# Performance work log

Hardware: AMD Instinct MI355X
Metric: run time of the kernel (lower is better)

Reference implementation:

```python
import jax, jax.numpy as jnp
from jax import lax

D_MODEL = 1024
BATCH = 16
SEQ = 4096
DEPTH = 1
DEC_BATCH = 128
DEC_SEQ = 1
PAST_LEN = 8192

HEAD_DIM = 64
HEADS_PER_GROUP = 4
DIL_GROUPS = ((128, 1), (512, 4), (2048, 16))
N_HEADS_A = HEADS_PER_GROUP * len(DIL_GROUPS)
D_ATTN = N_HEADS_A * HEAD_DIM
D_GMLP = 512
GMLP_GROUPS = 4
GMLP_GROUP_DIM = D_GMLP // GMLP_GROUPS
CHUNK = 128
D_FF = 2816
N_ADA = 9
EPS = 1e-6
IN_SPLITS = (D_ATTN, 2 * D_ATTN, 3 * D_ATTN, 3 * D_ATTN + D_GMLP, 3 * D_ATTN + 2 * D_GMLP,
             3 * D_ATTN + 2 * D_GMLP + D_MODEL)
D_IN = 3 * D_ATTN + 2 * D_GMLP + 2 * D_MODEL


def rms_norm(x, g):
    xf = x.astype(jnp.float32)
    r = lax.rsqrt(jnp.mean(xf * xf, axis=-1, keepdims=True) + EPS)
    return (xf * r).astype(x.dtype) * g


def layer_norm(x, g, b):
    xf = x.astype(jnp.float32)
    mu = jnp.mean(xf, axis=-1, keepdims=True)
    var = jnp.mean(jnp.square(xf - mu), axis=-1, keepdims=True)
    return ((xf - mu) * lax.rsqrt(var + EPS)).astype(x.dtype) * g + b


def swiglu(h, w_up, w_down):
    a, b = jnp.split(h @ w_up, 2, axis=-1)
    return (jax.nn.silu(a) * b) @ w_down


def dilated_attn_prompt(q, k, v, window, dil):
    B, S, H, dh = q.shape
    nk = window // dil
    span = nk * dil
    s_pad = -(-S // span) * span
    nb = s_pad // span

    def to_blocks(t):
        t = jnp.pad(t, ((0, 0), (0, s_pad - S), (0, 0), (0, 0)))
        return t.reshape(B, nb, nk, dil, H, dh).transpose(0, 3, 4, 1, 2, 5)

    def with_prev(t):
        prev = jnp.pad(t, ((0, 0), (0, 0), (0, 0), (1, 0), (0, 0), (0, 0)))[:, :, :, :-1]
        return jnp.concatenate([prev, t], axis=4)

    qb = to_blocks(q)
    k2 = with_prev(to_blocks(k))
    v2 = with_prev(to_blocks(v))
    s = jnp.einsum("brhnid,brhnjd->brhnij", qb, k2,
                   preferred_element_type=jnp.float32) * (dh ** -0.5)
    i = jnp.arange(nk)[:, None]
    j = jnp.arange(2 * nk)[None, :]
    band = (j >= i) & (j <= i + nk)
    not_before_start = (jnp.arange(nb) > 0)[:, None, None] | (j >= nk)[None]
    mask = band[None] & not_before_start
    s = jnp.where(mask, s, -jnp.inf)
    lse = jax.nn.logsumexp(s, axis=-1)
    p = jnp.exp(s - lse[..., None]).astype(v.dtype)
    o = jnp.einsum("brhnij,brhnjd->brhnid", p, v2)
    o = o.transpose(0, 3, 4, 1, 2, 5).reshape(B, s_pad, H, dh)[:, :S]
    lse = lse.transpose(0, 3, 4, 1, 2).reshape(B, s_pad, H)[:, :S]
    return o, lse


def dilated_attn_sample(q, k_all, v_all, window, dil):
    Bd, T, H, dh = q.shape
    L = k_all.shape[1] - T
    nk = window // dil
    idx = (L + jnp.arange(T))[:, None] - dil * jnp.arange(nk + 1)[None, :]
    valid = idx >= 0
    idx = jnp.maximum(idx, 0)
    kg = k_all[:, idx]
    vg = v_all[:, idx]
    s = jnp.einsum("bthd,btkhd->bthk", q, kg,
                   preferred_element_type=jnp.float32) * (dh ** -0.5)
    s = jnp.where(valid[None, :, None, :], s, -jnp.inf)
    lse = jax.nn.logsumexp(s, axis=-1)
    p = jnp.exp(s - lse[..., None]).astype(v_all.dtype)
    o = jnp.einsum("bthk,btkhd->bthd", p, vg)
    return o, lse


def token_mix(h, caches, w_in, w_ba, w_bb, w_o, v_ln_g, v_ln_b, w_s, b_s):
    B, T, _ = h.shape
    proj = h @ w_in
    q, k, v, u, vb, ga, gb = jnp.split(proj, IN_SPLITS, axis=-1)
    shp = (B, T, N_HEADS_A, HEAD_DIM)
    q, k, v = q.reshape(shp), k.reshape(shp), v.reshape(shp)

    outs, lses, kv_states = [], [], []
    for g, (win, dil) in enumerate(DIL_GROUPS):
        sl = slice(g * HEADS_PER_GROUP, (g + 1) * HEADS_PER_GROUP)
        kv_new = jnp.stack([k[:, :, sl], v[:, :, sl]], axis=2)
        if caches is None:
            kv_all = kv_new
            o, lse = dilated_attn_prompt(q[:, :, sl], k[:, :, sl], v[:, :, sl], win, dil)
        else:
            kv_all = jnp.concatenate([caches[g], kv_new], axis=1)
            o, lse = dilated_attn_sample(q[:, :, sl], kv_all[:, :, 0], kv_all[:, :, 1], win, dil)
        kv_states.append(kv_all[:, kv_all.shape[1] - min(win, kv_all.shape[1]):])
        outs.append(o)
        lses.append(lse)
    wts = jax.nn.softmax(jnp.stack(lses, axis=0), axis=0)
    attn = (jnp.stack(outs, axis=0) * wts[..., None].astype(h.dtype))
    attn = attn.transpose(1, 2, 0, 3, 4).reshape(B, T, D_ATTN)

    vn = layer_norm(vb, v_ln_g, v_ln_b)
    ws = w_s * jnp.tril(jnp.ones((CHUNK, CHUNK), w_s.dtype))
    if caches is None:
        vc = vn.reshape(B, T // CHUNK, CHUNK, GMLP_GROUPS, GMLP_GROUP_DIM)
        mixed = jnp.einsum("gij,bcjgd->bcigd", ws, vc) + b_s.T[None, None, :, :, None]
        v_state = vn[:, T - CHUNK:]
    else:
        vc = vn.reshape(B, T, GMLP_GROUPS, GMLP_GROUP_DIM)
        mixed = jnp.einsum("gij,bjgd->bigd", ws[:, :T, :T], vc) + b_s[:, :T].T[None, :, :, None]
        v_state = vn
    gm = u * mixed.reshape(B, T, D_GMLP)

    merged = jax.nn.sigmoid(ga) * (attn @ w_ba) + jax.nn.sigmoid(gb) * (gm @ w_bb)
    return merged @ w_o, (kv_states[0], kv_states[1], kv_states[2], v_state)


def decoder_layer(x, c, caches, ada_w, ada_b, norm_g, ffn1_up, ffn1_down, w_in, w_ba, w_bb, w_o,
                  v_ln_g, v_ln_b, w_s, b_s, ffn2_up, ffn2_down):
    B = c.shape[0]
    mod = (jax.nn.silu(c) @ ada_w + ada_b).reshape(B, N_ADA, D_MODEL)[:, None]

    def pre(i, t):
        return rms_norm(t, norm_g[i]) * (1 + mod[:, :, 3 * i + 1]) + mod[:, :, 3 * i]

    x = x + 0.5 * mod[:, :, 2] * swiglu(pre(0, x), ffn1_up, ffn1_down)
    y, states = token_mix(pre(1, x), caches, w_in, w_ba, w_bb, w_o, v_ln_g, v_ln_b, w_s, b_s)
    x = x + mod[:, :, 5] * y
    x = x + 0.5 * mod[:, :, 8] * swiglu(pre(2, x), ffn2_up, ffn2_down)
    return x, states


def setup_inputs(seed: int = 0) -> dict:
    key = jax.random.key(seed)
    ks = jax.random.split(key, 24)
    f32 = jnp.float32

    def nrm(k, shape, scale):
        return jax.random.normal(k, shape, f32) * scale

    lens = [min(w, PAST_LEN) for w, _ in DIL_GROUPS]
    return {
        "x_prompt": nrm(ks[0], (BATCH, SEQ, D_MODEL), 1.0),
        "x_sample": nrm(ks[1], (DEC_BATCH, DEC_SEQ, D_MODEL), 1.0),
        "c_prompt": nrm(ks[2], (BATCH, D_MODEL), 1.0),
        "c_sample": nrm(ks[3], (DEC_BATCH, D_MODEL), 1.0),
        "cache_kv_g0": nrm(ks[4], (DEPTH, DEC_BATCH, lens[0], 2, HEADS_PER_GROUP, HEAD_DIM), 1.0),
        "cache_kv_g1": nrm(ks[5], (DEPTH, DEC_BATCH, lens[1], 2, HEADS_PER_GROUP, HEAD_DIM), 1.0),
        "cache_kv_g2": nrm(ks[6], (DEPTH, DEC_BATCH, lens[2], 2, HEADS_PER_GROUP, HEAD_DIM), 1.0),
        "ada_w": nrm(ks[7], (DEPTH, D_MODEL, N_ADA * D_MODEL), 0.5 * D_MODEL ** -0.5),
        "ada_b": nrm(ks[8], (DEPTH, N_ADA * D_MODEL), 0.02),
        "norm_g": 1.0 + nrm(ks[9], (DEPTH, 3, D_MODEL), 0.02),
        "ffn1_up": nrm(ks[10], (DEPTH, D_MODEL, 2 * D_FF), D_MODEL ** -0.5),
        "ffn1_down": nrm(ks[11], (DEPTH, D_FF, D_MODEL), D_FF ** -0.5),
        "w_in": nrm(ks[12], (DEPTH, D_MODEL, D_IN), D_MODEL ** -0.5),
        "w_branch_a": nrm(ks[13], (DEPTH, D_ATTN, D_MODEL), D_ATTN ** -0.5),
        "w_branch_b": nrm(ks[14], (DEPTH, D_GMLP, D_MODEL), D_GMLP ** -0.5),
        "w_out": nrm(ks[15], (DEPTH, D_MODEL, D_MODEL), D_MODEL ** -0.5),
        "v_ln_g": 1.0 + nrm(ks[16], (DEPTH, D_GMLP), 0.02),
        "v_ln_b": nrm(ks[17], (DEPTH, D_GMLP), 0.02),
        "w_spatial": nrm(ks[18], (DEPTH, GMLP_GROUPS, CHUNK, CHUNK), CHUNK ** -0.5),
        "b_spatial": 1.0 + nrm(ks[19], (DEPTH, GMLP_GROUPS, CHUNK), 0.02),
        "ffn2_up": nrm(ks[20], (DEPTH, D_MODEL, 2 * D_FF), D_MODEL ** -0.5),
        "ffn2_down": nrm(ks[21], (DEPTH, D_FF, D_MODEL), D_FF ** -0.5),
        "final_g": 1.0 + nrm(ks[22], (D_MODEL,), 0.02),
    }


def reference(x_prompt, x_sample, c_prompt, c_sample, cache_kv_g0, cache_kv_g1, cache_kv_g2,
              ada_w, ada_b, norm_g, ffn1_up, ffn1_down, w_in, w_branch_a, w_branch_b, w_out,
              v_ln_g, v_ln_b, w_spatial, b_spatial, ffn2_up, ffn2_down, final_g):
    hp, hs = x_prompt, x_sample
    st_p, st_s = [], []
    for l in range(DEPTH):
        weights = (ada_w[l], ada_b[l], norm_g[l], ffn1_up[l], ffn1_down[l], w_in[l], w_branch_a[l],
                   w_branch_b[l], w_out[l], v_ln_g[l], v_ln_b[l], w_spatial[l], b_spatial[l],
                   ffn2_up[l], ffn2_down[l])
        hp, sp = decoder_layer(hp, c_prompt, None, *weights)
        hs, ss = decoder_layer(hs, c_sample, (cache_kv_g0[l], cache_kv_g1[l], cache_kv_g2[l]), *weights)
        st_p.append(sp)
        st_s.append(ss)
    y_prompt = rms_norm(hp, final_g)
    y_sample = rms_norm(hs, final_g)
    kv_g0_prompt = jnp.stack([s[0] for s in st_p])
    kv_g1_prompt = jnp.stack([s[1] for s in st_p])
    kv_g2_prompt = jnp.stack([s[2] for s in st_p])
    vrows_prompt = jnp.stack([s[3] for s in st_p])
    kv_g0_sample = jnp.stack([s[0] for s in st_s])
    kv_g1_sample = jnp.stack([s[1] for s in st_s])
    kv_g2_sample = jnp.stack([s[2] for s in st_s])
    vrows_sample = jnp.stack([s[3] for s in st_s])
    return (y_prompt, y_sample, kv_g0_prompt, kv_g1_prompt, kv_g2_prompt, vrows_prompt,
            kv_g0_sample, kv_g1_sample, kv_g2_sample, vrows_sample)
```

## Files before the change

kernel.hip:

```cpp
#include <hip/hip_runtime.h>
#include <cstdio>
#include <cstdint>

#define LAS __attribute__((address_space(3)))
#define GAS __attribute__((address_space(1)))
typedef unsigned short bf16_t;
typedef short bf16x8 __attribute__((ext_vector_type(8)));
typedef short s16x4 __attribute__((ext_vector_type(4)));
typedef float f32x4 __attribute__((ext_vector_type(4)));
typedef float f32x2 __attribute__((ext_vector_type(2)));
typedef float f32x16 __attribute__((ext_vector_type(16)));
typedef unsigned u32x4 __attribute__((ext_vector_type(4)));
typedef unsigned u32x2 __attribute__((ext_vector_type(2)));
typedef GAS unsigned gu32;

#ifndef SIMPLE_GEMM
#define SIMPLE_GEMM 0
#endif

constexpr int D = 1024, NB = 16, SEQ = 4096, MP = NB * SEQ  , DB = 128  , MPAD = MP + 256;
constexpr int FF = 2816, DIN = 5376, DATT = 768, DG = 512, KAG = DATT + DG  , NADA = 9 * D;
constexpr int NMOD = NB + DB;
constexpr float EPS = 1e-6f;
constexpr size_t O_YP = 0, O_YS = 67108864, O_KV0P = 67239936, O_KV1P = 68288512, O_KV2P = 72482816, O_VRP = 89260032,
// ... 291 lines not shown
#undef PG8_SA
#undef PG8_SB
#undef PG8_STAGE
#undef PG8_LDA
#undef PG8_LDB
#undef PG8_MMA
#undef PG8_WAIT_V
#undef PG8_WAIT_L
#undef PG8_BAR
#undef PG8_SCHED
}
}

constexpr int NWAVES = 8;
constexpr int NPH = 15;
#ifndef MK_N_LAUNCHES
#define MK_N_LAUNCHES 1
#endif
constexpr int N_LAUNCHES = MK_N_LAUNCHES;
static_assert(N_LAUNCHES == 1 || N_LAUNCHES == NPH, "MK_N_LAUNCHES is 1 or NPH");

constexpr size_t MiB = 1u << 20;
constexpr size_t WS_CTL = 0, CTL_ZERO_BYTES = 1 * MiB;
constexpr size_t WS_W1U = 2 * MiB, WS_W1D = 13 * MiB, WS_WIN = 19 * MiB, WS_WAB = 30 * MiB, WS_WO = 33 * MiB, WS_W2U = 35 * MiB, WS_W2D = 46 * MiB, WS_ADAW = 52 * MiB;
constexpr size_t WS_AADA = 70 * MiB;
constexpr size_t WS_MOD = 71 * MiB;
constexpr size_t WS_WSP = 77 * MiB;
constexpr size_t WS_XS = 78 * MiB;
constexpr size_t WS_PROJS = 79 * MiB;
constexpr size_t WS_LSE = 82 * MiB;
constexpr size_t WS_XN = 96 * MiB;
constexpr size_t WS_H = 226 * MiB;
constexpr size_t WS_QKV = 226 * MiB;
constexpr size_t WS_U = 514 * MiB;
constexpr size_t WS_VB = 580 * MiB;
// ... 91 lines not shown
    for (int o = 1; o < 64; o <<= 1) v += __shfl_xor(v, o);
    return v;
}
__device__ __forceinline__ float wave_max(float v) {
#pragma unroll
    for (int o = 1; o < 64; o <<= 1) v = fmaxf(v, __shfl_xor(v, o));
    return v;
}
__device__ __forceinline__ unsigned offb(unsigned row, unsigned ch) { return 256u * row + 16u * (ch ^ (((row & 3u) << 2) | ((row >> 2) & 3u))); }
typedef short v4i16_t __attribute__((ext_vector_type(4)));
__device__ __forceinline__ s16x4 tr_read(LAS unsigned char* p) { return __builtin_bit_cast(s16x4, __builtin_amdgcn_ds_read_tr16_b64_v4i16((LAS v4i16_t*)p)); }
__device__ __forceinline__ int crow(int reg, int h) { return (reg & 3) + 8 * (reg >> 2) + 4 * h; }
#define MFMA32(a, b, c) __builtin_amdgcn_mfma_f32_32x32x16_bf16((a), (b), (c), 0, 0, 0)
#define MFMA16(a, b, c) __builtin_amdgcn_mfma_f32_16x16x32_bf16((a), (b), (c), 0, 0, 0)

struct Args { const float* in[23]; float* out; unsigned char* ws; int ph_lo, ph_hi; };

__device__ __forceinline__ void p0_transpose_item(const float* W, int K, int N, bf16_t* WT, int ldt, int koff, int mode, LAS float* scr, int item, int lane) {
    const int nblk = N / 32, kb = item / nblk, nb = item % nblk, k0 = 64 * kb, n0 = 32 * nb;
#pragma unroll 8
    for (int i = 0; i < 32; ++i) { const int kk = 2 * i + (lane >> 5); scr[kk * 33 + (lane & 31)] = W[(size_t)(k0 + kk) * N + n0 + (lane & 31)]; }
    LDS_WAIT(); asm volatile("" ::: "memory");
    int rbase = n0;
    if (mode == 1) { const int j = n0 >= FF ? n0 - FF : n0; rbase = 256 * (j >> 7) + (j & 127) + (n0 >= FF ? 128 : 0); }
    const int c = lane & 7;
#pragma unroll
    for (int j = 0; j < 4; ++j) { const int n = (lane >> 3) + 8 * j; const LAS float* s = scr + (8 * c) * 33 + n;
        u32x4 o; o.x = cvt_pk_bf16(s[0 * 33], s[1 * 33]); o.y = cvt_pk_bf16(s[2 * 33], s[3 * 33]); o.z = cvt_pk_bf16(s[4 * 33], s[5 * 33]); o.w = cvt_pk_bf16(s[6 * 33], s[7 * 33]);
        *(u32x4*)(WT + (size_t)(rbase + n) * ldt + koff + k0 + 8 * c) = o; }
    LDS_WAIT(); asm volatile("" ::: "memory");
}
// ... 49 lines not shown
        const bool smp = blk >= MP / 32;
        const int nrows = smp ? 1 : 32;
        const float* src = smp ? XSmp + (size_t)(blk - MP / 32) * D : Y + (size_t)blk * 32 * D;
        float* dst = smp ? YS + (size_t)(blk - MP / 32) * D : Y + (size_t)blk * 32 * D;
        for (int rr = 0; rr < nrows; ++rr) {
            f32x4 v[4]; float ss = 0.f;
#pragma unroll
            for (int j = 0; j < 4; ++j) { v[j] = *(const f32x4*)(src + (size_t)rr * D + 4 * lane + 256 * j); ss += (v[j][0] * v[j][0] + v[j][1] * v[j][1]) + (v[j][2] * v[j][2] + v[j][3] * v[j][3]); }
            const float r = __builtin_amdgcn_rsqf(wave_sum(ss) * (1.0f / D) + EPS);
#pragma unroll
            for (int j = 0; j < 4; ++j) *(f32x4*)(dst + (size_t)rr * D + 4 * lane + 256 * j) = v[j] * r * cg[j];
        }
    }
}

__device__ __forceinline__ void attn_prompt_unit(LAS unsigned char* lds, const bf16_t* QKV, bf16_t* AG, float* LSE, int unit, int tid, int wave, int lane) {
    const int hp = unit & 1, rn = (unit >> 1) & 31, gb = unit >> 6, g = gb % 3, b = gb / 3;
    const int dsh = 2 * g, dil = 1 << dsh, r = rn & (dil - 1), n = rn >> dsh;
    const size_t tok0 = (size_t)b * SEQ + r;
    const int head0 = 4 * g + 2 * hp;
    LAS unsigned char* Kimg = lds; LAS unsigned char* Vimg = lds + 65536;
    const int jj_lo = (n == 0) ? 128 : 0;
#pragma unroll
    for (int it = 0; it < 8; ++it) {
        const int cid = it * 512 + tid, row = cid >> 4, ch = cid & 15;
        if (row >= jj_lo) {
            const size_t tok = tok0 + ((size_t)((n - 1) * 128 + row) << dsh);
            const bf16_t* src = QKV + tok * 2304 + head0 * 64 + ch * 8;
            const u32x4 kv = *(const u32x4*)(src + DATT), vv = *(const u32x4*)(src + 2 * DATT);
            *(LAS u32x4*)(Kimg + offb(row, ch)) = kv; *(LAS u32x4*)(Vimg + offb(row, ch)) = vv;
        }
    }
    const int hsel = wave >> 2, qsub = wave & 3, ql = lane & 31, h = lane >> 5;
    const size_t tokq = tok0 + ((size_t)(n * 128 + 32 * qsub + ql) << dsh);
    bf16x8 qf[4];
    { const bf16_t* qp = QKV + tokq * 2304 + (head0 + hsel) * 64 + 8 * h;
#pragma unroll
      for (int dc = 0; dc < 4; ++dc) qf[dc] = *(const bf16x8*)(qp + 16 * dc); }
    __syncthreads();
    f32x16 S[5];
    float mx = -INFINITY;
#pragma unroll
    for (int tt = 0; tt < 5; ++tt) {
        const int jt = qsub + tt;
        const bool tv = !(n == 0 && jt < 4);
        f32x16 s;
#pragma unroll
        for (int i = 0; i < 16; ++i) s[i] = 0.f;
        if (tv) {
#pragma unroll
            for (int dc = 0; dc < 4; ++dc) { const bf16x8 kf = *(const LAS bf16x8*)(Kimg + offb(32 * jt + ql, hsel * 8 + 2 * dc + h)); s = MFMA32(kf, qf[dc], s); }
        }
#pragma unroll
        for (int i = 0; i < 16; ++i) { const int kr = crow(i, h); bool ok = tv; if (tt == 0) ok = ok && (kr >= ql); if (tt == 4) ok = ok && (kr <= ql); s[i] = ok ? s[i] : -INFINITY; mx = fmaxf(mx, s[i]); }
        S[tt] = s;
    }
    mx = fmaxf(mx, __shfl_xor(mx, 32));
    const float cs = 0.125f * 1.44269504089f, mc = mx * cs;
    float l = 0.f;
#pragma unroll
    for (int tt = 0; tt < 5; ++tt)
#pragma unroll
        for (int i = 0; i < 16; ++i) { const float p = __builtin_amdgcn_exp2f(S[tt][i] * cs - mc); S[tt][i] = p; l += p; }
    l += __shfl_xor(l, 32);
    f32x16 o0, o1;
#pragma unroll
    for (int i = 0; i < 16; ++i) { o0[i] = 0.f; o1[i] = 0.f; }
    const int q4 = (lane & 15) >> 2, p4 = lane & 3, blk = (lane >> 4) & 1;
#pragma unroll
    for (int tt = 0; tt < 5; ++tt) {
        const int jt = qsub + tt;
        if (!(n == 0 && jt < 4)) {
#pragma unroll
            for (int s = 0; s < 2; ++s) {
                u32x4 pw;
                pw.x = cvt_pk_bf16(S[tt][8 * s + 0], S[tt][8 * s + 1]); pw.y = cvt_pk_bf16(S[tt][8 * s + 2], S[tt][8 * s + 3]);
                pw.z = cvt_pk_bf16(S[tt][8 * s + 4], S[tt][8 * s + 5]); pw.w = cvt_pk_bf16(S[tt][8 * s + 6], S[tt][8 * s + 7]);
                const bf16x8 pf = __builtin_bit_cast(bf16x8, pw);
                const int row0 = 32 * jt + 16 * s + 4 * h + q4;
#pragma unroll
                for (int c = 0; c < 2; ++c) {
                    const int chv = hsel * 8 + 4 * c + 2 * blk + (p4 >> 1);
                    const s16x4 lo = tr_read(Vimg + offb(row0, chv) + 8 * (p4 & 1)), hi = tr_read(Vimg + offb(row0 + 8, chv) + 8 * (p4 & 1));
                    const bf16x8 vf = __builtin_shufflevector(lo, hi, 0, 1, 2, 3, 4, 5, 6, 7);
                    if (c == 0) o0 = MFMA32(vf, pf, o0); else o1 = MFMA32(vf, pf, o1);
                }
            }
        }
    }
    const float inv = 1.0f / l;
    bf16_t* op = AG + tokq * KAG + (head0 + hsel) * 64 + 4 * h;
#pragma unroll
    for (int gq = 0; gq < 4; ++gq) {
        u32x2 w0, w1;
        w0.x = cvt_pk_bf16(o0[4 * gq] * inv, o0[4 * gq + 1] * inv); w0.y = cvt_pk_bf16(o0[4 * gq + 2] * inv, o0[4 * gq + 3] * inv);
        w1.x = cvt_pk_bf16(o1[4 * gq] * inv, o1[4 * gq + 1] * inv); w1.y = cvt_pk_bf16(o1[4 * gq + 2] * inv, o1[4 * gq + 3] * inv);
        *(u32x2*)(op + 8 * gq) = w0; *(u32x2*)(op + 32 + 8 * gq) = w1;
    }
    if (h == 0) LSE[tokq * 12 + head0 + hsel] = mx * 0.125f + __logf(l);
    __syncthreads();
}

__device__ __forceinline__ void gmlp_unit(LAS unsigned char* lds, const bf16_t* VB, const bf16_t* U, const bf16_t* WSP, const float* bsp, const float* lng, const float* lnb, bf16_t* AG, float* out,
                                          int unit, int wave, int lane) {
    const int b = unit >> 5, c = unit & 31;
    const size_t tokb = (size_t)b * SEQ + c * 128;
    {
        const f32x4 g0 = *(const f32x4*)(lng + 8 * lane), g1 = *(const f32x4*)(lng + 8 * lane + 4), b0 = *(const f32x4*)(lnb + 8 * lane), b1 = *(const f32x4*)(lnb + 8 * lane + 4);
        LAS unsigned char* img = lds + (lane >> 4) * 32768;
#pragma unroll 4
        for (int jr = 0; jr < 16; ++jr) {
            const int j = 16 * wave + jr;
            const u32x4 x = *(const u32x4*)(VB + (tokb + j) * DG + 8 * lane);
            f32x4 v0, v1; v0[0] = bflo(x.x); v0[1] = bfhi(x.x); v0[2] = bflo(x.y); v0[3] = bfhi(x.y); v1[0] = bflo(x.z); v1[1] = bfhi(x.z); v1[2] = bflo(x.w); v1[3] = bfhi(x.w);
            const float mean = wave_sum((v0[0] + v0[1]) + (v0[2] + v0[3]) + (v1[0] + v1[1]) + (v1[2] + v1[3])) * (1.0f / DG);
            v0 = v0 - mean; v1 = v1 - mean;
            const float var = wave_sum((v0[0] * v0[0] + v0[1] * v0[1]) + (v0[2] * v0[2] + v0[3] * v0[3]) + (v1[0] * v1[0] + v1[1] * v1[1]) + (v1[2] * v1[2] + v1[3] * v1[3])) * (1.0f / DG);
            const float rstd = __builtin_amdgcn_rsqf(var + EPS);
            v0 = v0 * rstd * g0 + b0; v1 = v1 * rstd * g1 + b1;
            if (c == 31) { float* vo = out + O_VRP + ((size_t)b * 128 + j) * DG + 8 * lane; *(f32x4*)vo = v0; *(f32x4*)(vo + 4) = v1; }
            u32x4 w; w.x = cvt_pk_bf16(v0[0], v0[1]); w.y = cvt_pk_bf16(v0[2], v0[3]); w.z = cvt_pk_bf16(v1[0], v1[1]); w.w = cvt_pk_bf16(v1[2], v1[3]);
            *(LAS u32x4*)(img + offb(j, lane & 15)) = w;
        }
    }
    __syncthreads();
    const int grp = wave >> 1, ql = lane & 31, h = lane >> 5, q4 = (lane & 15) >> 2, p4 = lane & 3, blk = (lane >> 4) & 1;
    LAS unsigned char* img = lds + grp * 32768;
    const bf16_t* wg = WSP + (size_t)grp * 128 * 128 + 8 * h;
#pragma unroll 1
    for (int cc = 0; cc < 2; ++cc) {
        const int c32 = (wave & 1) * 2 + cc;
        f32x16 acc[4];
#pragma unroll
        for (int it = 0; it < 4; ++it)
#pragma unroll
            for (int i = 0; i < 16; ++i) acc[it][i] = 0.f;
        const int chv = 4 * c32 + 2 * blk + (p4 >> 1);
#pragma unroll
        for (int s = 0; s < 8; ++s) {
            const int row0 = 16 * s + 8 * h + q4;
            const s16x4 lo = tr_read(img + offb(row0, chv) + 8 * (p4 & 1)), hi = tr_read(img + offb(row0 + 4, chv) + 8 * (p4 & 1));
            const bf16x8 af = __builtin_shufflevector(lo, hi, 0, 1, 2, 3, 4, 5, 6, 7);
#pragma unroll
            for (int it = s >> 1; it < 4; ++it) { const bf16x8 bfr = *(const bf16x8*)(wg + (size_t)(32 * it + ql) * 128 + 16 * s); acc[it] = MFMA32(af, bfr, acc[it]); }
        }
#pragma unroll
        for (int it = 0; it < 4; ++it) {
            const int i = 32 * it + ql; const float bias = bsp[grp * 128 + i];
            const size_t tok = tokb + i;
            const bf16_t* up = U + tok * DG + grp * 128 + 32 * c32 + 4 * h;
            bf16_t* gp = AG + tok * KAG + DATT + grp * 128 + 32 * c32 + 4 * h;
#pragma unroll
            for (int gq = 0; gq < 4; ++gq) { const u32x2 uu = *(const u32x2*)(up + 8 * gq);
                u32x2 w; w.x = cvt_pk_bf16(bflo(uu.x) * (acc[it][4 * gq] + bias), bfhi(uu.x) * (acc[it][4 * gq + 1] + bias)); w.y = cvt_pk_bf16(bflo(uu.y) * (acc[it][4 * gq + 2] + bias), bfhi(uu.y) * (acc[it][4 * gq + 3] + bias));
                *(u32x2*)(gp + 8 * gq) = w; }
        }
    }
    __syncthreads();
}

__device__ __forceinline__ void sample_unit(LAS unsigned char* lds, const float* PROJS, const float* c0, const float* c1, const float* c2, const float* wsp, const float* bsp, const float* lng, const float* lnb,
                                            bf16_t* AG, float* out, int b, int tid, int wave, int lane) {
    LAS float* qs = (LAS float*)(lds + SMP_OFF) + wave * 64;
    LAS float* ps = (LAS float*)(lds + SMP_OFF + 2048) + wave * 128;
    LAS float* osh = (LAS float*)(lds + SMP_OFF + 6144);
    LAS float* lsv = (LAS float*)(lds + SMP_OFF + 9216);
    const float* pr = PROJS + (size_t)b * DIN;
#pragma unroll 1
    for (int head = wave; head < 12; head += 8) {
        const int g = head >> 2, hh = head & 3, dsh = 2 * g, L = 128 << dsh;
        const float* cg = (g == 0 ? c0 : (g == 1 ? c1 : c2)) + (size_t)b * L * 512;
        const float qv = pr[head * 64 + lane];
        qs[lane] = qv;
// ... 1 lines not shown
        float sc[2];
#pragma unroll
        for (int kk = 0; kk < 2; ++kk) {
            const float* kp = cg + ((size_t)(lane + 64 * kk) << dsh) * 512 + hh * 64;
            float d = 0.f;
#pragma unroll
            for (int j = 0; j < 16; ++j) { const f32x4 kv = *(const f32x4*)(kp + 4 * j); const f32x4 q4v = *(const LAS f32x4*)(qs + 4 * j); d += (kv[0] * q4v[0] + kv[1] * q4v[1]) + (kv[2] * q4v[2] + kv[3] * q4v[3]); }
            sc[kk] = d * 0.125f;
        }
        const float snew = wave_sum(qv * pr[DATT + head * 64 + lane]) * 0.125f;
        const float mx = wave_max(fmaxf(fmaxf(sc[0], sc[1]), snew));
        const float p0 = __expf(sc[0] - mx), p1 = __expf(sc[1] - mx), pn = __expf(snew - mx);
        const float l = wave_sum(p0 + p1) + pn;
        ps[lane] = p0; ps[lane + 64] = p1;
        LDS_WAIT(); asm volatile("" ::: "memory");
        float o = pn * pr[2 * DATT + head * 64 + lane];
        const float* vp = cg + 256 + hh * 64 + lane;
#pragma unroll 8
        for (int m = 0; m < 128; ++m) o += ps[m] * vp[((size_t)m << dsh) * 512];
        osh[head * 64 + lane] = o / l;
        if (lane == 0) lsv[head] = mx + __logf(l);
        LDS_WAIT(); asm volatile("" ::: "memory");
    }
    __syncthreads();
    for (int t = tid; t < DATT; t += NWAVES * 64) {
        const int head = t >> 6, hh = head & 3, g = head >> 2;
        const float l0 = lsv[hh], l1 = lsv[4 + hh], l2 = lsv[8 + hh], m = fmaxf(l0, fmaxf(l1, l2));
        const float e0 = __expf(l0 - m), e1 = __expf(l1 - m), e2 = __expf(l2 - m);
        const float w = (g == 0 ? e0 : (g == 1 ? e1 : e2)) / (e0 + e1 + e2);
        AG[(size_t)(MP + b) * KAG + t] = (bf16_t)(cvt_pk_bf16(osh[t] * w, 0.f) & 0xffffu);
    }
    if (wave == 4) {
        const int grp = lane >> 4;
        f32x4 v0 = *(const f32x4*)(pr + 2816 + 8 * lane), v1 = *(const f32x4*)(pr + 2816 + 8 * lane + 4);
        const float mean = wave_sum((v0[0] + v0[1]) + (v0[2] + v0[3]) + (v1[0] + v1[1]) + (v1[2] + v1[3])) * (1.0f / DG);
// ... 50 lines not shown
#define MOD WSF(WS_MOD)
#define WSP WSB(WS_WSP)
#define XS WSF(WS_XS)
#define PROJS WSF(WS_PROJS)
#define LSE WSF(WS_LSE)
#define XN WSB(WS_XN)
#define HB WSB(WS_H)
#define QKV WSB(WS_QKV)
#define UB WSB(WS_U)
#define VBB WSB(WS_VB)
#define SA WSB(WS_SA)
#define SB WSB(WS_SB)
#define AG WSB(WS_AG)
#define MG WSB(WS_MG)
#define YP (out + O_YP)
#define LANE_VARS() int tidv = threadIdx.x; asm volatile("" : "+v"(tidv)); const int lane = tidv & 63, fr = lane & 15, fq = lane >> 4; (void)lane; (void)fr; (void)fq
__global__ void __launch_bounds__(NWAVES * 64, 2) fwd_kernel(Args args) {
    extern __shared__ __attribute__((aligned(16))) unsigned char lds_raw[];
    LAS unsigned char* lds = (LAS unsigned char*)lds_raw;
    const int tid = threadIdx.x, wave = __builtin_amdgcn_readfirstlane(tid >> 6);
    const int G = gridDim.x, bx = blockIdx.x;
    const int vcu = (G % 8 == 0) ? (bx % 8) * (G / 8) + bx / 8 : bx;
    const int gw = vcu * NWAVES + wave, NGW = G * NWAVES;
    const size_t gt = (size_t)vcu * (NWAVES * 64) + tid, NT = (size_t)G * (NWAVES * 64);
    unsigned char* ws = args.ws;
    unsigned* ctl = (unsigned*)(ws + WS_CTL);
    for (int u = tid; u < (LDS_BYTES - LDSCTL_OFF) / 4; u += NWAVES * 64) ((LAS unsigned*)(lds + LDSCTL_OFF))[u] = 0u;
    __syncthreads();
    volatile LAS unsigned* MISC = (volatile LAS unsigned*)(lds + MISC_OFF);
    XcdBarrier bar; bar.bar = ctl + CW_BAR; bar.x = 0; bar.st = nullptr;
    if (N_LAUNCHES == 1) bar = xcd_barrier_post(ctl + CW_BAR, MISC + 8);
#define GRID_BAR() do { if (N_LAUNCHES == 1) xcd_barrier(bar); } while (0)
    const int lo = args.ph_lo, hi = args.ph_hi;
#define IN(k) (lo <= (k) && (k) < hi)
#define BOTH(k) (IN(k) && IN((k) + 1))
    float* const out = args.out;
#if SIMPLE_GEMM
#define RUN_GEMM(EPI, g, S, E) pg8::gemm_simple<EPI, pg8::StaticOrder>(g, S, E)
#else
#define RUN_GEMM(EPI, g, S, E) pg8::gemm_phase<EPI, pg8::StaticOrder, true, true>(lds + RING_OFF, g, S, E)
#endif

    if (IN(0)) {
        LANE_VARS();
        LAS float* scr = (LAS float*)(lds + RING_OFF + wave * 16384);
        constexpr int I_ADA = (D / 64) * (NADA / 32), I_UP = (D / 64) * (2 * FF / 32), I_DN = (FF / 64) * (D / 32), I_IN = (D / 64) * (DIN / 32), I_A = (DATT / 64) * (D / 32), I_B = (DG / 64) * (D / 32), I_O = (D / 64) * (D / 32);
        constexpr int NITEMS = I_ADA + 2 * I_UP + 2 * I_DN + I_IN + I_A + I_B + I_O;
// ... 76 lines not shown
            skinny_dot<1>(acc, XN + (size_t)(MP + srow) * D + 8 * fq, bp, bp, D / 32);
            *(f32x4*)(PROJS + (size_t)srow * DIN + col) = acc[0];
            if (col >= DATT && col < 3 * DATT) {
                const int isv = col >= 2 * DATT ? 1 : 0, cc = col - (isv ? 2 * DATT : DATT), g = cc >> 8, L = 128 << (2 * g);
                const size_t ob = (g == 0 ? O_KV0S : (g == 1 ? O_KV1S : O_KV2S)) + ((size_t)srow * L + (L - 1)) * 512 + isv * 256 + (cc & 255);
                *(f32x4*)(out + ob) = acc[0];
            }
        }
        pg8::Gemm g{XN, WIN, MP, DIN, D}; pg8::StaticOrder S; S.init(MP, DIN, G, bx); pg8::EpiProj E{QKV, UB, VBB, SA, SB, out};
        RUN_GEMM(pg8::EpiProj, g, S, E);
        if (BOTH(6)) GRID_BAR();
    }

    if (IN(7)) {
        LANE_VARS();
        for (int u = vcu; u < NB * 3 * 32 * 2; u += G) attn_prompt_unit(lds + RING_OFF, QKV, AG, LSE, u, tidv, wave, lane);
        for (int u = vcu; u < NB * 32; u += G) gmlp_unit(lds + RING_OFF, VBB, UB, WSP, b_sp, v_ln_g, v_ln_b, AG, out, u, wave, lane);
        for (int u = vcu; u < DB; u += G) sample_unit(lds, PROJS, cache0, cache1, cache2, w_sp, b_sp, v_ln_g, v_ln_b, AG, out, u, tidv, wave, lane);
        if (BOTH(7)) GRID_BAR();
    }

    if (IN(8)) {
        for (size_t i = gt; i < (size_t)MP * 96; i += NT) {
            const size_t t = i / 96; const int ch = (int)(i - t * 96), head = ch >> 3, hh = head & 3, g = head >> 2;
            const float l0 = LSE[t * 12 + hh], l1 = LSE[t * 12 + 4 + hh], l2 = LSE[t * 12 + 8 + hh], m = fmaxf(l0, fmaxf(l1, l2));
            const float e0 = __expf(l0 - m), e1 = __expf(l1 - m), e2 = __expf(l2 - m);
            const float w = (g == 0 ? e0 : (g == 1 ? e1 : e2)) / (e0 + e1 + e2);
            u32x4* p = (u32x4*)(AG + t * KAG + ch * 8); const u32x4 v = *p;
            u32x4 o; o.x = cvt_pk_bf16(bflo(v.x) * w, bfhi(v.x) * w); o.y = cvt_pk_bf16(bflo(v.y) * w, bfhi(v.y) * w); o.z = cvt_pk_bf16(bflo(v.z) * w, bfhi(v.z) * w); o.w = cvt_pk_bf16(bflo(v.w) * w, bfhi(v.w) * w);
            *p = o;
        }
        if (BOTH(8)) GRID_BAR();
    }

    if (IN(9)) {
        LANE_VARS();
        for (int it = vcu; it < D / 16; it += G) {
// ... 44 lines not shown
            fprintf(stderr, "kernel_launch: unexpected shapes: n_in %d, in0 %d, out %d, ws %zu (need %zu); nothing launched\n", n_in, n_in > 0 ? in_sizes[0] : -1, out_size, ws_size, (size_t)WS_END); grid = -1; return; }
        int dev = 0, cus = 0, per_cu = 0;
        if (hipGetDevice(&dev) != hipSuccess || hipDeviceGetAttribute(&cus, hipDeviceAttributeMultiprocessorCount, dev) != hipSuccess) { fprintf(stderr, "kernel_launch: device query failed\n"); grid = -1; return; }
        if (hipFuncSetAttribute((const void*)fwd_kernel, hipFuncAttributeMaxDynamicSharedMemorySize, LDS_BYTES) != hipSuccess) { fprintf(stderr, "kernel_launch: hipFuncSetAttribute failed\n"); grid = -1; return; }
        if (hipOccupancyMaxActiveBlocksPerMultiprocessor(&per_cu, (const void*)fwd_kernel, NWAVES * 64, LDS_BYTES) != hipSuccess || per_cu < 1)
            fprintf(stderr, "kernel_launch: note: occupancy query reports %d workgroups per CU\n", per_cu);
        (void)hipGetLastError();
        grid = cus;
    }
    if (grid < 0) return;
    if (hipMemsetAsync((char*)d_ws + WS_CTL, 0, CTL_ZERO_BYTES, stream) != hipSuccess) { fprintf(stderr, "kernel_launch: hipMemsetAsync failed\n"); return; }
    Args a{};
    for (int i = 0; i < 23; ++i) a.in[i] = (const float*)d_in[i];
    a.out = (float*)d_out; a.ws = (unsigned char*)d_ws;
    for (int li = 0; li < N_LAUNCHES; ++li) {
        a.ph_lo = (N_LAUNCHES == 1) ? 0 : li; a.ph_hi = (N_LAUNCHES == 1) ? NPH : li + 1;
        hipLaunchKernelGGL(fwd_kernel, dim3(grid), dim3(NWAVES * 64), LDS_BYTES, stream, a);
        const hipError_t le = hipPeekAtLastError();
        if (le != hipSuccess) { fprintf(stderr, "kernel_launch: launch %d failed: %s\n", li, hipGetErrorName(le)); break; }
    }
}
```

Measured before the change: 4.287 ms.

## Pipeline attention loads, online softmax, register-cached gMLP weights, vectorised decode PV

Splits the prompt attention unit into load/write/compute stages so the next unit's K/V and Q are prefetched into registers while the current one computes. The score pass becomes a per-tile online softmax, dropping the five stored score tiles. The gMLP phase keeps the spatial weight fragments in registers across units and batches its v-row loads. The sample attention PV loop uses vectorised f32x4 loads with a cross-lane reduction. Launch segmentation is generalised to arbitrary phase ranges with per-launch barrier words. Risks include higher register pressure, which could cause spills at 2 waves per SIMD.

```diff
diff --git a/kernel.hip b/kernel.hip
--- a/kernel.hip
+++ b/kernel.hip
@@ -329,11 +329,12 @@
 
 constexpr int NWAVES = 8;
 constexpr int NPH = 15;
-#ifndef MK_N_LAUNCHES
-#define MK_N_LAUNCHES 1
+#ifndef MK_SEGS
+#define MK_SEGS {0, NPH}
 #endif
-constexpr int N_LAUNCHES = MK_N_LAUNCHES;
-static_assert(N_LAUNCHES == 1 || N_LAUNCHES == NPH, "MK_N_LAUNCHES is 1 or NPH");
+constexpr int SEGS[] = MK_SEGS;
+constexpr int N_LAUNCHES = (int)(sizeof(SEGS) / sizeof(int)) / 2;
+static_assert(N_LAUNCHES >= 1 && N_LAUNCHES <= 16, "1..16 launch segments");
 
 constexpr size_t MiB = 1u << 20;
 constexpr size_t WS_CTL = 0, CTL_ZERO_BYTES = 1 * MiB;
@@ -455,7 +456,7 @@
 #define MFMA32(a, b, c) __builtin_amdgcn_mfma_f32_32x32x16_bf16((a), (b), (c), 0, 0, 0)
 #define MFMA16(a, b, c) __builtin_amdgcn_mfma_f32_16x16x32_bf16((a), (b), (c), 0, 0, 0)
 
-struct Args { const float* in[23]; float* out; unsigned char* ws; int ph_lo, ph_hi; };
+struct Args { const float* in[23]; float* out; unsigned char* ws; int ph_lo, ph_hi, li, pad; };
 
 __device__ __forceinline__ void p0_transpose_item(const float* W, int K, int N, bf16_t* WT, int ldt, int koff, int mode, LAS float* scr, int item, int lane) {
     const int nblk = N / 32, kb = item / nblk, nb = item % nblk, k0 = 64 * kb, n0 = 32 * nb;
@@ -535,70 +536,82 @@
     }
 }
 
-__device__ __forceinline__ void attn_prompt_unit(LAS unsigned char* lds, const bf16_t* QKV, bf16_t* AG, float* LSE, int unit, int tid, int wave, int lane) {
-    const int hp = unit & 1, rn = (unit >> 1) & 31, gb = unit >> 6, g = gb % 3, b = gb / 3;
-    const int dsh = 2 * g, dil = 1 << dsh, r = rn & (dil - 1), n = rn >> dsh;
-    const size_t tok0 = (size_t)b * SEQ + r;
-    const int head0 = 4 * g + 2 * hp;
-    LAS unsigned char* Kimg = lds; LAS unsigned char* Vimg = lds + 65536;
-    const int jj_lo = (n == 0) ? 128 : 0;
+struct AttnUnit { int hp, g, b, dsh, r, n, head0; size_t tok0; };
+__device__ __forceinline__ AttnUnit attn_decode(int unit) {
+    AttnUnit a; a.hp = unit & 1; const int rn = (unit >> 1) & 31, gb = unit >> 6; a.g = gb % 3; a.b = gb / 3;
+    a.dsh = 2 * a.g; const int dil = 1 << a.dsh; a.r = rn & (dil - 1); a.n = rn >> a.dsh; a.tok0 = (size_t)a.b * SEQ + a.r; a.head0 = 4 * a.g + 2 * a.hp; return a;
+}
+__device__ __forceinline__ void attn_load(const bf16_t* QKV, int unit, int tid, u32x4 (&kreg)[8], u32x4 (&vreg)[8]) {
+    const AttnUnit a = attn_decode(unit);
+    const int jj_lo = (a.n == 0) ? 128 : 0;
 #pragma unroll
     for (int it = 0; it < 8; ++it) {
         const int cid = it * 512 + tid, row = cid >> 4, ch = cid & 15;
         if (row >= jj_lo) {
-            const size_t tok = tok0 + ((size_t)((n - 1) * 128 + row) << dsh);
-            const bf16_t* src = QKV + tok * 2304 + head0 * 64 + ch * 8;
-            const u32x4 kv = *(const u32x4*)(src + DATT), vv = *(const u32x4*)(src + 2 * DATT);
-            *(LAS u32x4*)(Kimg + offb(row, ch)) = kv; *(LAS u32x4*)(Vimg + offb(row, ch)) = vv;
-        }
-    }
+            const size_t tok = a.tok0 + ((size_t)((a.n - 1) * 128 + row) << a.dsh);
+            const bf16_t* src = QKV + tok * 2304 + a.head0 * 64 + ch * 8;
+            kreg[it] = *(const u32x4*)(src + DATT); vreg[it] = *(const u32x4*)(src + 2 * DATT);
+        }
+    }
+}
+__device__ __forceinline__ void attn_load_q(const bf16_t* QKV, int unit, int wave, int lane, bf16x8 (&qf)[4]) {
+    const AttnUnit a = attn_decode(unit);
     const int hsel = wave >> 2, qsub = wave & 3, ql = lane & 31, h = lane >> 5;
-    const size_t tokq = tok0 + ((size_t)(n * 128 + 32 * qsub + ql) << dsh);
-    bf16x8 qf[4];
-    { const bf16_t* qp = QKV + tokq * 2304 + (head0 + hsel) * 64 + 8 * h;
-#pragma unroll
-      for (int dc = 0; dc < 4; ++dc) qf[dc] = *(const bf16x8*)(qp + 16 * dc); }
-    __syncthreads();
-    f32x16 S[5];
-    float mx = -INFINITY;
-#pragma unroll
-    for (int tt = 0; tt < 5; ++tt) {
-        const int jt = qsub + tt;
-        const bool tv = !(n == 0 && jt < 4);
-        f32x16 s;
-#pragma unroll
-        for (int i = 0; i < 16; ++i) s[i] = 0.f;
-        if (tv) {
-#pragma unroll
-            for (int dc = 0; dc < 4; ++dc) { const bf16x8 kf = *(const LAS bf16x8*)(Kimg + offb(32 * jt + ql, hsel * 8 + 2 * dc + h)); s = MFMA32(kf, qf[dc], s); }
-        }
-#pragma unroll
-        for (int i = 0; i < 16; ++i) { const int kr = crow(i, h); bool ok = tv; if (tt == 0) ok = ok && (kr >= ql); if (tt == 4) ok = ok && (kr <= ql); s[i] = ok ? s[i] : -INFINITY; mx = fmaxf(mx, s[i]); }
-        S[tt] = s;
-    }
-    mx = fmaxf(mx, __shfl_xor(mx, 32));
-    const float cs = 0.125f * 1.44269504089f, mc = mx * cs;
-    float l = 0.f;
-#pragma unroll
-    for (int tt = 0; tt < 5; ++tt)
-#pragma unroll
-        for (int i = 0; i < 16; ++i) { const float p = __builtin_amdgcn_exp2f(S[tt][i] * cs - mc); S[tt][i] = p; l += p; }
-    l += __shfl_xor(l, 32);
+    const size_t tokq = a.tok0 + ((size_t)(a.n * 128 + 32 * qsub + ql) << a.dsh);
+    const bf16_t* qp = QKV + tokq * 2304 + (a.head0 + hsel) * 64 + 8 * h;
+#pragma unroll
+    for (int dc = 0; dc < 4; ++dc) qf[dc] = *(const bf16x8*)(qp + 16 * dc);
+}
+__device__ __forceinline__ void attn_write(LAS unsigned char* lds, int unit, int tid, const u32x4 (&kreg)[8], const u32x4 (&vreg)[8]) {
+    const AttnUnit a = attn_decode(unit);
+    const int jj_lo = (a.n == 0) ? 128 : 0;
+    LAS unsigned char* Kimg = lds; LAS unsigned char* Vimg = lds + 65536;
+#pragma unroll
+    for (int it = 0; it < 8; ++it) {
+        const int cid = it * 512 + tid, row = cid >> 4, ch = cid & 15;
+        if (row >= jj_lo) { *(LAS u32x4*)(Kimg + offb(row, ch)) = kreg[it]; *(LAS u32x4*)(Vimg + offb(row, ch)) = vreg[it]; }
+    }
+}
+__device__ __forceinline__ void attn_compute(LAS unsigned char* lds, bf16_t* AG, float* LSE, int unit, int wave, int lane, const bf16x8 (&qf)[4]) {
+    const AttnUnit a = attn_decode(unit);
+    const int n = a.n;
+    LAS unsigned char* Kimg = lds; LAS unsigned char* Vimg = lds + 65536;
+    const int hsel = wave >> 2, qsub = wave & 3, ql = lane & 31, h = lane >> 5;
+    const int q4 = (lane & 15) >> 2, p4 = lane & 3, blk = (lane >> 4) & 1;
+    const size_t tokq = a.tok0 + ((size_t)(n * 128 + 32 * qsub + ql) << a.dsh);
+    const float cs = 0.125f * 1.44269504089f;
     f32x16 o0, o1;
 #pragma unroll
     for (int i = 0; i < 16; ++i) { o0[i] = 0.f; o1[i] = 0.f; }
-    const int q4 = (lane & 15) >> 2, p4 = lane & 3, blk = (lane >> 4) & 1;
+    float m = -INFINITY, l = 0.f;
 #pragma unroll
     for (int tt = 0; tt < 5; ++tt) {
         const int jt = qsub + tt;
         if (!(n == 0 && jt < 4)) {
-#pragma unroll
-            for (int s = 0; s < 2; ++s) {
+            f32x16 s;
+#pragma unroll
+            for (int i = 0; i < 16; ++i) s[i] = 0.f;
+#pragma unroll
+            for (int dc = 0; dc < 4; ++dc) { const bf16x8 kf = *(const LAS bf16x8*)(Kimg + offb(32 * jt + ql, hsel * 8 + 2 * dc + h)); s = MFMA32(kf, qf[dc], s); }
+            float tm = -INFINITY;
+#pragma unroll
+            for (int i = 0; i < 16; ++i) { const int kr = crow(i, h); bool ok = true; if (tt == 0) ok = (kr >= ql); if (tt == 4) ok = (kr <= ql); s[i] = ok ? s[i] : -INFINITY; tm = fmaxf(tm, s[i]); }
+            tm = fmaxf(tm, __shfl_xor(tm, 32));
+            const float mn = fmaxf(m, tm), alpha = __builtin_amdgcn_exp2f((m - mn) * cs), mc = mn * cs;
+            m = mn;
+            float ps = 0.f;
+#pragma unroll
+            for (int i = 0; i < 16; ++i) { const float p = __builtin_amdgcn_exp2f(s[i] * cs - mc); s[i] = p; ps += p; }
+            l = l * alpha + ps;
+#pragma unroll
+            for (int i = 0; i < 16; ++i) { o0[i] *= alpha; o1[i] *= alpha; }
+#pragma unroll
+            for (int ks = 0; ks < 2; ++ks) {
                 u32x4 pw;
-                pw.x = cvt_pk_bf16(S[tt][8 * s + 0], S[tt][8 * s + 1]); pw.y = cvt_pk_bf16(S[tt][8 * s + 2], S[tt][8 * s + 3]);
-                pw.z = cvt_pk_bf16(S[tt][8 * s + 4], S[tt][8 * s + 5]); pw.w = cvt_pk_bf16(S[tt][8 * s + 6], S[tt][8 * s + 7]);
+                pw.x = cvt_pk_bf16(s[8 * ks + 0], s[8 * ks + 1]); pw.y = cvt_pk_bf16(s[8 * ks + 2], s[8 * ks + 3]);
+                pw.z = cvt_pk_bf16(s[8 * ks + 4], s[8 * ks + 5]); pw.w = cvt_pk_bf16(s[8 * ks + 6], s[8 * ks + 7]);
                 const bf16x8 pf = __builtin_bit_cast(bf16x8, pw);
-                const int row0 = 32 * jt + 16 * s + 4 * h + q4;
+                const int row0 = 32 * jt + 16 * ks + 4 * h + q4;
 #pragma unroll
                 for (int c = 0; c < 2; ++c) {
                     const int chv = hsel * 8 + 4 * c + 2 * blk + (p4 >> 1);
@@ -609,8 +622,9 @@
             }
         }
     }
+    l += __shfl_xor(l, 32);
     const float inv = 1.0f / l;
-    bf16_t* op = AG + tokq * KAG + (head0 + hsel) * 64 + 4 * h;
+    bf16_t* op = AG + tokq * KAG + (a.head0 + hsel) * 64 + 4 * h;
 #pragma unroll
     for (int gq = 0; gq < 4; ++gq) {
         u32x2 w0, w1;
@@ -618,66 +632,95 @@
         w1.x = cvt_pk_bf16(o1[4 * gq] * inv, o1[4 * gq + 1] * inv); w1.y = cvt_pk_bf16(o1[4 * gq + 2] * inv, o1[4 * gq + 3] * inv);
         *(u32x2*)(op + 8 * gq) = w0; *(u32x2*)(op + 32 + 8 * gq) = w1;
     }
-    if (h == 0) LSE[tokq * 12 + head0 + hsel] = mx * 0.125f + __logf(l);
-    __syncthreads();
-}
-
-__device__ __forceinline__ void gmlp_unit(LAS unsigned char* lds, const bf16_t* VB, const bf16_t* U, const bf16_t* WSP, const float* bsp, const float* lng, const float* lnb, bf16_t* AG, float* out,
-                                          int unit, int wave, int lane) {
-    const int b = unit >> 5, c = unit & 31;
-    const size_t tokb = (size_t)b * SEQ + c * 128;
+    if (h == 0) LSE[tokq * 12 + a.head0 + hsel] = m * 0.125f + __logf(l);
+}
+__device__ __forceinline__ void attn_prompt_phase(LAS unsigned char* lds, const bf16_t* QKV, bf16_t* AG, float* LSE, int vcu, int G, int tid, int wave, int lane) {
+    constexpr int NU = NB * 3 * 32 * 2;
+    u32x4 kreg[8], vreg[8]; bf16x8 qn[4], qc[4];
+    int u = vcu;
+    if (u < NU) { attn_load(QKV, u, tid, kreg, vreg); attn_load_q(QKV, u, wave, lane, qn); }
+    while (u < NU) {
+        attn_write(lds, u, tid, kreg, vreg);
+#pragma unroll
+        for (int dc = 0; dc < 4; ++dc) qc[dc] = qn[dc];
+        __syncthreads();
+        const int un = u + G;
+        if (un < NU) { attn_load(QKV, un, tid, kreg, vreg); attn_load_q(QKV, un, wave, lane, qn); }
+        attn_compute(lds, AG, LSE, u, wave, lane, qc);
+        __syncthreads();
+        u = un;
+    }
+}
+
+__device__ __forceinline__ void gmlp_phase(LAS unsigned char* lds, const bf16_t* VB, const bf16_t* U, const bf16_t* WSP, const float* bsp, const float* lng, const float* lnb, bf16_t* AG, float* out,
+                                           int vcu, int G, int wave, int lane) {
+    const int grp = wave >> 1, ql = lane & 31, h = lane >> 5, q4 = (lane & 15) >> 2, p4 = lane & 3, blk = (lane >> 4) & 1;
+    bf16x8 bw[20];
     {
-        const f32x4 g0 = *(const f32x4*)(lng + 8 * lane), g1 = *(const f32x4*)(lng + 8 * lane + 4), b0 = *(const f32x4*)(lnb + 8 * lane), b1 = *(const f32x4*)(lnb + 8 * lane + 4);
-        LAS unsigned char* img = lds + (lane >> 4) * 32768;
-#pragma unroll 4
-        for (int jr = 0; jr < 16; ++jr) {
-            const int j = 16 * wave + jr;
-            const u32x4 x = *(const u32x4*)(VB + (tokb + j) * DG + 8 * lane);
-            f32x4 v0, v1; v0[0] = bflo(x.x); v0[1] = bfhi(x.x); v0[2] = bflo(x.y); v0[3] = bfhi(x.y); v1[0] = bflo(x.z); v1[1] = bfhi(x.z); v1[2] = bflo(x.w); v1[3] = bfhi(x.w);
-            const float mean = wave_sum((v0[0] + v0[1]) + (v0[2] + v0[3]) + (v1[0] + v1[1]) + (v1[2] + v1[3])) * (1.0f / DG);
-            v0 = v0 - mean; v1 = v1 - mean;
-            const float var = wave_sum((v0[0] * v0[0] + v0[1] * v0[1]) + (v0[2] * v0[2] + v0[3] * v0[3]) + (v1[0] * v1[0] + v1[1] * v1[1]) + (v1[2] * v1[2] + v1[3] * v1[3])) * (1.0f / DG);
-            const float rstd = __builtin_amdgcn_rsqf(var + EPS);
-            v0 = v0 * rstd * g0 + b0; v1 = v1 * rstd * g1 + b1;
-            if (c == 31) { float* vo = out + O_VRP + ((size_t)b * 128 + j) * DG + 8 * lane; *(f32x4*)vo = v0; *(f32x4*)(vo + 4) = v1; }
-            u32x4 w; w.x = cvt_pk_bf16(v0[0], v0[1]); w.y = cvt_pk_bf16(v0[2], v0[3]); w.z = cvt_pk_bf16(v1[0], v1[1]); w.w = cvt_pk_bf16(v1[2], v1[3]);
-            *(LAS u32x4*)(img + offb(j, lane & 15)) = w;
-        }
-    }
-    __syncthreads();
-    const int grp = wave >> 1, ql = lane & 31, h = lane >> 5, q4 = (lane & 15) >> 2, p4 = lane & 3, blk = (lane >> 4) & 1;
-    LAS unsigned char* img = lds + grp * 32768;
-    const bf16_t* wg = WSP + (size_t)grp * 128 * 128 + 8 * h;
+        const bf16_t* wg = WSP + (size_t)grp * 128 * 128 + 8 * h;
+        int idx = 0;
+#pragma unroll
+        for (int s = 0; s < 8; ++s)
+#pragma unroll
+            for (int it = s >> 1; it < 4; ++it) { bw[idx] = *(const bf16x8*)(wg + (size_t)(32 * it + ql) * 128 + 16 * s); ++idx; }
+    }
+    const f32x4 g0 = *(const f32x4*)(lng + 8 * lane), g1 = *(const f32x4*)(lng + 8 * lane + 4), b0 = *(const f32x4*)(lnb + 8 * lane), b1 = *(const f32x4*)(lnb + 8 * lane + 4);
+    for (int unit = vcu; unit < NB * 32; unit += G) {
+        const int b = unit >> 5, c = unit & 31;
+        const size_t tokb = (size_t)b * SEQ + c * 128;
+        {
+            LAS unsigned char* img = lds + (lane >> 4) * 32768;
+            u32x4 xr[16];
+#pragma unroll
+            for (int jr = 0; jr < 16; ++jr) xr[jr] = *(const u32x4*)(VB + (tokb + 16 * wave + jr) * DG + 8 * lane);
+#pragma unroll
+            for (int jr = 0; jr < 16; ++jr) {
+                const int j = 16 * wave + jr; const u32x4 x = xr[jr];
+                f32x4 v0, v1; v0[0] = bflo(x.x); v0[1] = bfhi(x.x); v0[2] = bflo(x.y); v0[3] = bfhi(x.y); v1[0] = bflo(x.z); v1[1] = bfhi(x.z); v1[2] = bflo(x.w); v1[3] = bfhi(x.w);
+                const float mean = wave_sum((v0[0] + v0[1]) + (v0[2] + v0[3]) + (v1[0] + v1[1]) + (v1[2] + v1[3])) * (1.0f / DG);
+                v0 = v0 - mean; v1 = v1 - mean;
+                const float var = wave_sum((v0[0] * v0[0] + v0[1] * v0[1]) + (v0[2] * v0[2] + v0[3] * v0[3]) + (v1[0] * v1[0] + v1[1] * v1[1]) + (v1[2] * v1[2] + v1[3] * v1[3])) * (1.0f / DG);
+                const float rstd = __builtin_amdgcn_rsqf(var + EPS);
+                v0 = v0 * rstd * g0 + b0; v1 = v1 * rstd * g1 + b1;
+                if (c == 31) { float* vo = out + O_VRP + ((size_t)b * 128 + j) * DG + 8 * lane; *(f32x4*)vo = v0; *(f32x4*)(vo + 4) = v1; }
+                u32x4 w; w.x = cvt_pk_bf16(v0[0], v0[1]); w.y = cvt_pk_bf16(v0[2], v0[3]); w.z = cvt_pk_bf16(v1[0], v1[1]); w.w = cvt_pk_bf16(v1[2], v1[3]);
+                *(LAS u32x4*)(img + offb(j, lane & 15)) = w;
+            }
+        }
+        __syncthreads();
+        LAS unsigned char* img = lds + grp * 32768;
 #pragma unroll 1
-    for (int cc = 0; cc < 2; ++cc) {
-        const int c32 = (wave & 1) * 2 + cc;
-        f32x16 acc[4];
-#pragma unroll
-        for (int it = 0; it < 4; ++it)
-#pragma unroll
-            for (int i = 0; i < 16; ++i) acc[it][i] = 0.f;
-        const int chv = 4 * c32 + 2 * blk + (p4 >> 1);
-#pragma unroll
-        for (int s = 0; s < 8; ++s) {
-            const int row0 = 16 * s + 8 * h + q4;
-            const s16x4 lo = tr_read(img + offb(row0, chv) + 8 * (p4 & 1)), hi = tr_read(img + offb(row0 + 4, chv) + 8 * (p4 & 1));
-            const bf16x8 af = __builtin_shufflevector(lo, hi, 0, 1, 2, 3, 4, 5, 6, 7);
-#pragma unroll
-            for (int it = s >> 1; it < 4; ++it) { const bf16x8 bfr = *(const bf16x8*)(wg + (size_t)(32 * it + ql) * 128 + 16 * s); acc[it] = MFMA32(af, bfr, acc[it]); }
-        }
-#pragma unroll
-        for (int it = 0; it < 4; ++it) {
-            const int i = 32 * it + ql; const float bias = bsp[grp * 128 + i];
-            const size_t tok = tokb + i;
-            const bf16_t* up = U + tok * DG + grp * 128 + 32 * c32 + 4 * h;
-            bf16_t* gp = AG + tok * KAG + DATT + grp * 128 + 32 * c32 + 4 * h;
-#pragma unroll
-            for (int gq = 0; gq < 4; ++gq) { const u32x2 uu = *(const u32x2*)(up + 8 * gq);
-                u32x2 w; w.x = cvt_pk_bf16(bflo(uu.x) * (acc[it][4 * gq] + bias), bfhi(uu.x) * (acc[it][4 * gq + 1] + bias)); w.y = cvt_pk_bf16(bflo(uu.y) * (acc[it][4 * gq + 2] + bias), bfhi(uu.y) * (acc[it][4 * gq + 3] + bias));
-                *(u32x2*)(gp + 8 * gq) = w; }
-        }
-    }
-    __syncthreads();
+        for (int cc = 0; cc < 2; ++cc) {
+            const int c32 = (wave & 1) * 2 + cc;
+            f32x16 acc[4];
+#pragma unroll
+            for (int it = 0; it < 4; ++it)
+#pragma unroll
+                for (int i = 0; i < 16; ++i) acc[it][i] = 0.f;
+            const int chv = 4 * c32 + 2 * blk + (p4 >> 1);
+            int idx = 0;
+#pragma unroll
+            for (int s = 0; s < 8; ++s) {
+                const int row0 = 16 * s + 8 * h + q4;
+                const s16x4 lo = tr_read(img + offb(row0, chv) + 8 * (p4 & 1)), hi = tr_read(img + offb(row0 + 4, chv) + 8 * (p4 & 1));
+                const bf16x8 af = __builtin_shufflevector(lo, hi, 0, 1, 2, 3, 4, 5, 6, 7);
+#pragma unroll
+                for (int it = s >> 1; it < 4; ++it) { acc[it] = MFMA32(af, bw[idx], acc[it]); ++idx; }
+            }
+#pragma unroll
+            for (int it = 0; it < 4; ++it) {
+                const int i = 32 * it + ql; const float bias = bsp[grp * 128 + i];
+                const size_t tok = tokb + i;
+                const bf16_t* up = U + tok * DG + grp * 128 + 32 * c32 + 4 * h;
+                bf16_t* gp = AG + tok * KAG + DATT + grp * 128 + 32 * c32 + 4 * h;
+#pragma unroll
+                for (int gq = 0; gq < 4; ++gq) { const u32x2 uu = *(const u32x2*)(up + 8 * gq);
+                    u32x2 w; w.x = cvt_pk_bf16(bflo(uu.x) * (acc[it][4 * gq] + bias), bfhi(uu.x) * (acc[it][4 * gq + 1] + bias)); w.y = cvt_pk_bf16(bflo(uu.y) * (acc[it][4 * gq + 2] + bias), bfhi(uu.y) * (acc[it][4 * gq + 3] + bias));
+                    *(u32x2*)(gp + 8 * gq) = w; }
+            }
+        }
+        __syncthreads();
+    }
 }
 
 __device__ __forceinline__ void sample_unit(LAS unsigned char* lds, const float* PROJS, const float* c0, const float* c1, const float* c2, const float* wsp, const float* bsp, const float* lng, const float* lnb,
@@ -709,11 +752,17 @@
         const float l = wave_sum(p0 + p1) + pn;
         ps[lane] = p0; ps[lane + 64] = p1;
         LDS_WAIT(); asm volatile("" ::: "memory");
-        float o = pn * pr[2 * DATT + head * 64 + lane];
-        const float* vp = cg + 256 + hh * 64 + lane;
+        {
+            const int ks = lane >> 4, dq = lane & 15;
+            const float* vp = cg + 256 + hh * 64 + 4 * dq;
+            f32x4 o4 = (f32x4){0.f, 0.f, 0.f, 0.f};
+            if (ks == 0) o4 = *(const f32x4*)(pr + 2 * DATT + head * 64 + 4 * dq) * pn;
 #pragma unroll 8
-        for (int m = 0; m < 128; ++m) o += ps[m] * vp[((size_t)m << dsh) * 512];
-        osh[head * 64 + lane] = o / l;
+            for (int it = 0; it < 32; ++it) { const int m = 4 * it + ks; o4 += *(const f32x4*)(vp + ((size_t)m << dsh) * 512) * ps[m]; }
+#pragma unroll
+            for (int e = 0; e < 4; ++e) { float t = o4[e]; t += __shfl_xor(t, 16); t += __shfl_xor(t, 32); o4[e] = t; }
+            if (ks == 0) *(LAS f32x4*)(osh + head * 64 + 4 * dq) = o4 * (1.0f / l);
+        }
         if (lane == 0) lsv[head] = mx + __logf(l);
         LDS_WAIT(); asm volatile("" ::: "memory");
     }
@@ -794,7 +843,7 @@
 #define AG WSB(WS_AG)
 #define MG WSB(WS_MG)
 #define YP (out + O_YP)
-#define LANE_VARS() int tidv = threadIdx.x; asm volatile("" : "+v"(tidv)); const int lane = tidv & 63, fr = lane & 15, fq = lane >> 4; (void)lane; (void)fr; (void)fq
+#define LANE_VARS() int tidv = threadIdx.x; asm volatile("" : "+v"(tidv)); const int lane = tidv & 63, fr = lane & 15, fq = lane >> 4; const size_t gt = (size_t)vcu * (NWAVES * 64) + tidv; (void)lane; (void)fr; (void)fq; (void)gt
 __global__ void __launch_bounds__(NWAVES * 64, 2) fwd_kernel(Args args) {
     extern __shared__ __attribute__((aligned(16))) unsigned char lds_raw[];
     LAS unsigned char* lds = (LAS unsigned char*)lds_raw;
@@ -802,15 +851,15 @@
     const int G = gridDim.x, bx = blockIdx.x;
     const int vcu = (G % 8 == 0) ? (bx % 8) * (G / 8) + bx / 8 : bx;
     const int gw = vcu * NWAVES + wave, NGW = G * NWAVES;
-    const size_t gt = (size_t)vcu * (NWAVES * 64) + tid, NT = (size_t)G * (NWAVES * 64);
+    const size_t NT = (size_t)G * (NWAVES * 64);
     unsigned char* ws = args.ws;
     unsigned* ctl = (unsigned*)(ws + WS_CTL);
     for (int u = tid; u < (LDS_BYTES - LDSCTL_OFF) / 4; u += NWAVES * 64) ((LAS unsigned*)(lds + LDSCTL_OFF))[u] = 0u;
     __syncthreads();
     volatile LAS unsigned* MISC = (volatile LAS unsigned*)(lds + MISC_OFF);
     XcdBarrier bar; bar.bar = ctl + CW_BAR; bar.x = 0; bar.st = nullptr;
-    if (N_LAUNCHES == 1) bar = xcd_barrier_post(ctl + CW_BAR, MISC + 8);
-#define GRID_BAR() do { if (N_LAUNCHES == 1) xcd_barrier(bar); } while (0)
+    bar = xcd_barrier_post(ctl + CW_BAR + args.li * XCD_BAR_WORDS, MISC + 8);
+#define GRID_BAR() xcd_barrier(bar)
     const int lo = args.ph_lo, hi = args.ph_hi;
 #define IN(k) (lo <= (k) && (k) < hi)
 #define BOTH(k) (IN(k) && IN((k) + 1))
@@ -917,13 +966,14 @@
 
     if (IN(7)) {
         LANE_VARS();
-        for (int u = vcu; u < NB * 3 * 32 * 2; u += G) attn_prompt_unit(lds + RING_OFF, QKV, AG, LSE, u, tidv, wave, lane);
-        for (int u = vcu; u < NB * 32; u += G) gmlp_unit(lds + RING_OFF, VBB, UB, WSP, b_sp, v_ln_g, v_ln_b, AG, out, u, wave, lane);
+        attn_prompt_phase(lds + RING_OFF, QKV, AG, LSE, vcu, G, tidv, wave, lane);
+        gmlp_phase(lds + RING_OFF, VBB, UB, WSP, b_sp, v_ln_g, v_ln_b, AG, out, vcu, G, wave, lane);
         for (int u = vcu; u < DB; u += G) sample_unit(lds, PROJS, cache0, cache1, cache2, w_sp, b_sp, v_ln_g, v_ln_b, AG, out, u, tidv, wave, lane);
         if (BOTH(7)) GRID_BAR();
     }
 
     if (IN(8)) {
+        LANE_VARS();
         for (size_t i = gt; i < (size_t)MP * 96; i += NT) {
             const size_t t = i / 96; const int ch = (int)(i - t * 96), head = ch >> 3, hh = head & 3, g = head >> 2;
             const float l0 = LSE[t * 12 + hh], l1 = LSE[t * 12 + 4 + hh], l2 = LSE[t * 12 + 8 + hh], m = fmaxf(l0, fmaxf(l1, l2));
@@ -998,7 +1048,7 @@
     for (int i = 0; i < 23; ++i) a.in[i] = (const float*)d_in[i];
     a.out = (float*)d_out; a.ws = (unsigned char*)d_ws;
     for (int li = 0; li < N_LAUNCHES; ++li) {
-        a.ph_lo = (N_LAUNCHES == 1) ? 0 : li; a.ph_hi = (N_LAUNCHES == 1) ? NPH : li + 1;
+        a.ph_lo = SEGS[2 * li]; a.ph_hi = SEGS[2 * li + 1]; a.li = li; a.pad = 0;
         hipLaunchKernelGGL(fwd_kernel, dim3(grid), dim3(NWAVES * 64), LDS_BYTES, stream, a);
         const hipError_t le = hipPeekAtLastError();
         if (le != hipSuccess) { fprintf(stderr, "kernel_launch: launch %d failed: %s\n", li, hipGetErrorName(le)); break; }
```

Result: no change. 4.240 ms (-1.1%).
